# Kernel tuning notes

Measured on AMD Instinct MI355X. Metric: run time of the kernel, lower is better.

## Reference

```python
"""Hybrid chunk-causal streaming-encoder trunk: DEPTH post-norm (DeepNorm) layers.

Each layer has two adaLN-modulated sub-layers.
  1. Token mixing: the modulated stream h feeds ONE combined input projection whose
     columns are split among three parallel head groups and the branch gates:
       A  differential attention (4 heads, two softmax maps per head, learned lambda,
          block-causal chunk mask, no positional encoding)
       B  forgetting attention (4 heads, FoX cumulative log-forget-gate logit bias,
          per-frame causal, no other positional encoding)
       C  multi-scale retention (4 heads, per-head decay, rotary angles,
          chunkwise-recurrent form, swish output gate)
     Each branch is projected to D_MODEL, merged with per-channel sigmoid gates
     (one per branch), then one output projection.
  2. Channel mixing: gated MLP with causal depthwise conv (width 3) before GELU.
  After each sub-layer: x <- LayerNorm(alpha * x + gate_c * sublayer(modulate(x, c))).
Inputs: x (BATCH, SEQ, D_MODEL) float32, c (BATCH, D_MODEL) float32, plus weights.
Output: (BATCH, SEQ, D_MODEL).
"""
import math
import jax, jax.numpy as jnp
from jax import lax
import numpy as np

D_MODEL = 1024
BATCH = 2
SEQ = 8192
DEPTH = 4

CHUNK = 64
QBLK = 128
A_HEADS = 4
A_DQK = 64
A_DV = 2 * A_DQK
B_HEADS = 4
B_DH = 128
C_HEADS = 4
C_DK = 128
C_DV = 256
ROPE_BASE = 10000.0
N_BRANCH = 3
D_FF = 2816
CONV_W = 3
LN_EPS = 1e-5
ALPHA = (2 * DEPTH) ** 0.25
BETA = (8 * DEPTH) ** -0.25

SPLITS = (A_HEADS * 2 * A_DQK, A_HEADS * 2 * A_DQK, A_HEADS * A_DV,
          B_HEADS * B_DH, B_HEADS * B_DH, B_HEADS * B_DH, B_HEADS,
          C_HEADS * C_DK, C_HEADS * C_DK, C_HEADS * C_DV, C_HEADS * C_DV,
          N_BRANCH * D_MODEL)
D_IN = int(sum(SPLITS))
SPLIT_IDX = tuple(int(v) for v in np.cumsum(SPLITS)[:-1])


def _layernorm(x, g, b):
    xf = x.astype(jnp.float32)
    mu = jnp.mean(xf, -1, keepdims=True)
    var = jnp.mean(jnp.square(xf - mu), -1, keepdims=True)
    return ((xf - mu) * lax.rsqrt(var + LN_EPS) * g + b).astype(x.dtype)


def _head_rmsnorm(o, g):
    of = o.astype(jnp.float32)
    of = of * lax.rsqrt(jnp.mean(jnp.square(of), -1, keepdims=True) + LN_EPS)
    return of * g.reshape(o.shape[2], o.shape[3])


def _head_groupnorm(o, g):
    of = o.astype(jnp.float32)
    mu = jnp.mean(of, -1, keepdims=True)
    var = jnp.mean(jnp.square(of - mu), -1, keepdims=True)
    return (of - mu) * lax.rsqrt(var + LN_EPS) * g.reshape(o.shape[2], o.shape[3])


def _query_blocks(t):
    t = t.reshape((t.shape[0], t.shape[1] // QBLK, QBLK) + t.shape[2:])
    return jnp.moveaxis(t, 1, 0)


def _merge_blocks(o):
    o = jnp.moveaxis(o, 0, 1)
    return o.reshape((o.shape[0], o.shape[1] * o.shape[2]) + o.shape[3:])


def _diff_attention(q, k, v, lam):
    S_ = q.shape[1]
    scale = A_DQK ** -0.5
    k_chunk = jnp.arange(S_) // CHUNK

    def block(args):
        qb, i = args
        s = jnp.einsum('bqhmd,bkhmd->bhmqk', qb, k).astype(jnp.float32) * scale
        q_chunk = (i * QBLK + jnp.arange(QBLK)) // CHUNK
        mask = k_chunk[None, :] <= q_chunk[:, None]
        p = jax.nn.softmax(jnp.where(mask, s, -jnp.inf), axis=-1)
        a = p[:, :, 0] - lam * p[:, :, 1]
        return jnp.einsum('bhqk,bkhe->bqhe', a.astype(v.dtype), v)

    o = lax.map(block, (_query_blocks(q), jnp.arange(S_ // QBLK)))
    return _merge_blocks(o)


def _forgetting_attention(q, k, v, log_f):
    S_ = q.shape[1]
    scale = B_DH ** -0.5
    F = jnp.cumsum(log_f, axis=1)
    Fk = jnp.transpose(F, (0, 2, 1))[:, :, None, :]
    pos = jnp.arange(S_)

    def block(args):
        qb, Fq, i = args
        s = jnp.einsum('bqhd,bkhd->bhqk', qb, k).astype(jnp.float32) * scale
        s = s + jnp.transpose(Fq, (0, 2, 1))[..., None] - Fk
        q_pos = i * QBLK + jnp.arange(QBLK)
        mask = pos[None, :] <= q_pos[:, None]
        p = jax.nn.softmax(jnp.where(mask, s, -jnp.inf), axis=-1)
        return jnp.einsum('bhqk,bkhd->bqhd', p.astype(v.dtype), v)

    o = lax.map(block, (_query_blocks(q), _query_blocks(F), jnp.arange(S_ // QBLK)))
    return _merge_blocks(o)


def _rotary(t, pos):
    half = t.shape[-1] // 2
    inv = 1.0 / (ROPE_BASE ** jnp.linspace(0.0, 1.0, half, dtype=jnp.float32))
    ang = pos.astype(jnp.float32)[:, None] * inv[None, :]
    cos, sin = jnp.cos(ang)[None, :, None, :], jnp.sin(ang)[None, :, None, :]
    tf = t.astype(jnp.float32)
    t1, t2 = tf[..., :half], tf[..., half:]
    return jnp.concatenate([t1 * cos - t2 * sin, t1 * sin + t2 * cos], axis=-1)


def _retention(q, k, v):
    B_, S_ = q.shape[0], q.shape[1]
    nc = S_ // CHUNK
    log_gamma = jnp.log(1.0 - 2.0 ** (-5.0 - jnp.arange(C_HEADS, dtype=jnp.float32)))
    pos = jnp.arange(S_)
    qc = _rotary(q, pos).reshape(B_, nc, CHUNK, C_HEADS, C_DK)
    kc = (_rotary(k, pos) * C_DK ** -0.5).reshape(B_, nc, CHUNK, C_HEADS, C_DK)
    vc = v.astype(jnp.float32).reshape(B_, nc, CHUNK, C_HEADS, C_DV)
    i = jnp.arange(CHUNK, dtype=jnp.float32)
    diff = i[:, None] - i[None, :]
    dmask = jnp.where(diff >= 0, jnp.exp(log_gamma[:, None, None] * jnp.maximum(diff, 0.0)), 0.0)
    s = jnp.einsum('bnihd,bnjhd->bnhij', qc, kc) * dmask
    inner = jnp.einsum('bnhij,bnjhe->bnihe', s, vc)
    q_dec = qc * jnp.exp(log_gamma[None, :] * (i[:, None] + 1.0))[:, :, None]
    k_dec = kc * jnp.exp(log_gamma[None, :] * (CHUNK - 1.0 - i[:, None]))[:, :, None]
    chunk_decay = jnp.exp(log_gamma * CHUNK)[None, :, None, None]

    def step(R, xs):
        qd, kd, vv = xs
        cross = jnp.einsum('bihd,bhde->bihe', qd, R)
        R = chunk_decay * R + jnp.einsum('bjhd,bjhe->bhde', kd, vv)
        return R, cross

    R0 = jnp.zeros((B_, C_HEADS, C_DK, C_DV), jnp.float32)
    _, cross = lax.scan(step, R0, (jnp.moveaxis(q_dec, 1, 0), jnp.moveaxis(k_dec, 1, 0),
                                   jnp.moveaxis(vc, 1, 0)))
    o = inner + jnp.moveaxis(cross, 0, 1)
    return o.reshape(B_, S_, C_HEADS, C_DV)


def _token_mixer(h, w_in, b_in, lam, lam_init, g_diff, g_ret, w_pa, w_pb, w_pc, w_out):
    B_, S_, _ = h.shape
    z = h @ w_in + b_in
    aq, ak, av, bq, bk, bv, bf, cq, ck, cv, cg, gates = jnp.split(z, SPLIT_IDX, axis=-1)
    ya = _diff_attention(aq.reshape(B_, S_, A_HEADS, 2, A_DQK), ak.reshape(B_, S_, A_HEADS, 2, A_DQK),
                         av.reshape(B_, S_, A_HEADS, A_DV), lam)
    ya = (_head_rmsnorm(ya, g_diff) * (1.0 - lam_init)).astype(h.dtype).reshape(B_, S_, -1)
    yb = _forgetting_attention(bq.reshape(B_, S_, B_HEADS, B_DH), bk.reshape(B_, S_, B_HEADS, B_DH),
                               bv.reshape(B_, S_, B_HEADS, B_DH),
                               jax.nn.log_sigmoid(bf.astype(jnp.float32)))
    yb = yb.reshape(B_, S_, -1)
    yc = _retention(cq.reshape(B_, S_, C_HEADS, C_DK), ck.reshape(B_, S_, C_HEADS, C_DK),
                    cv.reshape(B_, S_, C_HEADS, C_DV))
    yc = _head_groupnorm(yc, g_ret).astype(h.dtype).reshape(B_, S_, -1) * jax.nn.silu(cg)
    ga, gb, gc = jnp.split(jax.nn.sigmoid(gates), N_BRANCH, axis=-1)
    m = ga * (ya @ w_pa) + gb * (yb @ w_pb) + gc * (yc @ w_pc)
    return m @ w_out


def _conv_ffn(h, w_up, w_conv, b_conv, w_down):
    S_ = h.shape[1]
    u, g = jnp.split(h @ w_up, 2, axis=-1)
    up = jnp.pad(u, ((0, 0), (CONV_W - 1, 0), (0, 0)))
    conv = b_conv + up[:, 0:S_] * w_conv[0]
    for j in range(1, CONV_W):
        conv = conv + up[:, j:j + S_] * w_conv[j]
    return (jax.nn.gelu(conv, approximate=False) * g) @ w_down


def setup_inputs(seed: int = 0) -> dict:
    key = jax.random.key(seed)
    ks = jax.random.split(key, 24)
    nrm = lambda k, shape, s: jax.random.normal(k, shape, jnp.float32) * s
    D = D_MODEL
    return {
        "x": nrm(ks[0], (BATCH, SEQ, D), 1.0),
        "c": nrm(ks[1], (BATCH, D), 1.0),
        "w_ada": nrm(ks[2], (DEPTH, D, 6 * D), D ** -0.5),
        "b_ada": nrm(ks[3], (DEPTH, 6 * D), 0.02),
        "w_in": nrm(ks[4], (DEPTH, D, D_IN), D ** -0.5),
        "b_in": nrm(ks[5], (DEPTH, D_IN), 0.02),
        "lam_q1": nrm(ks[6], (DEPTH, A_DQK), 0.1),
        "lam_k1": nrm(ks[7], (DEPTH, A_DQK), 0.1),
        "lam_q2": nrm(ks[8], (DEPTH, A_DQK), 0.1),
        "lam_k2": nrm(ks[9], (DEPTH, A_DQK), 0.1),
        "g_diff": 1.0 + nrm(ks[10], (DEPTH, A_HEADS * A_DV), 0.02),
        "g_ret": 1.0 + nrm(ks[11], (DEPTH, C_HEADS * C_DV), 0.02),
        "w_pa": nrm(ks[12], (DEPTH, A_HEADS * A_DV, D), (A_HEADS * A_DV) ** -0.5),
        "w_pb": nrm(ks[13], (DEPTH, B_HEADS * B_DH, D), (B_HEADS * B_DH) ** -0.5),
        "w_pc": nrm(ks[14], (DEPTH, C_HEADS * C_DV, D), (C_HEADS * C_DV) ** -0.5),
        "w_out": nrm(ks[15], (DEPTH, D, D), BETA * D ** -0.5),
        "ln_g": 1.0 + nrm(ks[16], (DEPTH, 2, D), 0.02),
        "ln_b": nrm(ks[17], (DEPTH, 2, D), 0.02),
        "w_up": nrm(ks[18], (DEPTH, D, 2 * D_FF), D ** -0.5),
        "w_conv": nrm(ks[19], (DEPTH, CONV_W, D_FF), CONV_W ** -0.5),
        "b_conv": nrm(ks[20], (DEPTH, D_FF), 0.02),
        "w_down": nrm(ks[21], (DEPTH, D_FF, D), BETA * D_FF ** -0.5),
    }


def reference(x, c, w_ada, b_ada, w_in, b_in, lam_q1, lam_k1, lam_q2, lam_k2, g_diff, g_ret,
              w_pa, w_pb, w_pc, w_out, ln_g, ln_b, w_up, w_conv, b_conv, w_down):
    c_act = jax.nn.silu(c)
    for l in range(DEPTH):
        mod = c_act @ w_ada[l] + b_ada[l]
        sh1, sc1, gt1, sh2, sc2, gt2 = [m[:, None, :] for m in jnp.split(mod, 6, axis=-1)]
        lam_init = 0.8 - 0.6 * math.exp(-0.3 * l)
        lam = (jnp.exp(jnp.sum(lam_q1[l].astype(jnp.float32) * lam_k1[l].astype(jnp.float32)))
               - jnp.exp(jnp.sum(lam_q2[l].astype(jnp.float32) * lam_k2[l].astype(jnp.float32)))
               + lam_init)
        h = x * (1.0 + sc1) + sh1
        y = _token_mixer(h, w_in[l], b_in[l], lam, lam_init, g_diff[l], g_ret[l],
                         w_pa[l], w_pb[l], w_pc[l], w_out[l])
        x = _layernorm(ALPHA * x + gt1 * y, ln_g[l, 0], ln_b[l, 0])
        h = x * (1.0 + sc2) + sh2
        y = _conv_ffn(h, w_up[l], w_conv[l], b_conv[l], w_down[l])
        x = _layernorm(ALPHA * x + gt2 * y, ln_g[l, 1], ln_b[l, 1])
    return x
```

## Files before the change

kernel.hip:

```cpp
#include <hip/hip_runtime.h>
#include <hip/hip_cooperative_groups.h>
#include <cstdio>
#include <cstdint>
namespace cg = cooperative_groups;

typedef unsigned short bf16_t;
typedef short bf16x8 __attribute__((ext_vector_type(8)));
typedef float f32x4 __attribute__((ext_vector_type(4)));

constexpr int Dm = 1024, NB = 2, S = 8192, T = NB * S, DEPTH = 4, DFF = 2816, DIN = 9220, NIN = 9216;
constexpr float LN_EPS = 1e-5f;
constexpr float LOG2E = 1.4426950408889634f;
#define ALPHA_F 1.681792830507429f

#define DI __device__ __forceinline__
DI int otid() { int t = threadIdx.x; asm volatile("" : "+v"(t)); return t; }
DI int obid() { int b = blockIdx.x; asm volatile("" : "+s"(b)); return b; }

typedef __bf16 hbf2 __attribute__((ext_vector_type(2)));
typedef float f32x2 __attribute__((ext_vector_type(2)));
DI bf16_t f2bf(float x) { return __builtin_bit_cast(unsigned short, (__bf16)x); }
DI float bf2f(bf16_t v) { return __uint_as_float(((unsigned)v) << 16); }
DI float bflo(unsigned w) { return __uint_as_float(w << 16); }
DI float bfhi(unsigned w) { return __uint_as_float(w & 0xffff0000u); }
DI unsigned pack2(float a, float b) { f32x2 v = {a, b}; return __builtin_bit_cast(unsigned, __builtin_convertvector(v, hbf2)); }

struct Params {
    const float *x, *c, *w_ada, *b_ada, *w_in, *b_in, *lq1, *lk1, *lq2, *lk2, *g_diff, *g_ret, *w_pa, *w_pb, *w_pc, *w_out, *ln_g, *ln_b, *w_up, *w_conv, *b_conv, *w_down;
    float* out;
    unsigned* ctr; unsigned* bar;
    float *mod, *lamv, *wf, *binp, *cstab, *xbuf, *vbuf, *logf, *F, *oc;
    bf16_t *WinT, *WpaT, *WpbT, *WpcT, *WoutT, *WupT, *WdownT;
    bf16_t *h, *qa, *ka, *vta, *qb, *kb, *vtb, *cq, *ck, *cv, *cg, *gates, *oa, *yb, *ya, *yc, *ug, *act, *ckT, *kv;
};

#define LDS_BARRIER() do { asm volatile("s_waitcnt lgkmcnt(0)" ::: "memory"); __builtin_amdgcn_s_barrier(); asm volatile("" ::: "memory"); } while (0)
constexpr int BM = 128, BN = 128, BK = 64, LDP = BK + 8;
constexpr int SMEM_BYTES = 2 * (BM + BN) * LDP * 2;

DI int win_map(int n) {
    if (n < 3072) return n;
    if (n < 4096) { int r = n - 3072; int seg = r >> 9; r &= 511; int head = r >> 7; int c = r & 127; return 3076 + seg * 512 + head * 128 + (c >> 1) + 64 * (c & 1); }
    return n + 4;
}

DI void convert_tile(const float* __restrict__ src, int ldsrc, bf16_t* __restrict__ dst, int K, int tiles_n, int tile, int kind, float* lds) {
    const int tn = tile % tiles_n, tk = tile / tiles_n;
    const int tx = otid() & 63, ty = otid() >> 6;
    const int n = tn * 64 + tx;
    const int sn = kind == 1 ? win_map(n) : n;
    __syncthreads();
#pragma unroll 4
    for (int r = 0; r < 16; ++r) {
        const int kk = ty * 16 + r;
        lds[kk * 65 + tx] = src[(size_t)(tk * 64 + kk) * ldsrc + sn];
    }
    __syncthreads();
#pragma unroll 4
    for (int r = 0; r < 16; ++r) {
        const int nn = ty * 16 + r;
        dst[(size_t)(tn * 64 + nn) * K + tk * 64 + tx] = f2bf(lds[tx * 65 + nn]);
    }
}

DI void convert_layer(const Params& p, int l, float* lds) {
    const int n_in = 16 * 144, n_pa = 8 * 16, n_pb = 8 * 16, n_pc = 16 * 16, n_out = 16 * 16, n_up = 16 * 88, n_dn = 44 * 16;
    const int total = n_in + n_pa + n_pb + n_pc + n_out + n_up + n_dn;
    for (int it = obid(); it < total; it += gridDim.x) {
        int t = it;
        if (t < n_in) { convert_tile(p.w_in + (size_t)l * Dm * DIN, DIN, p.WinT, 1024, 144, t, 1, lds); continue; } t -= n_in;
        if (t < n_pa) { convert_tile(p.w_pa + (size_t)l * 512 * Dm, Dm, p.WpaT, 512, 16, t, 0, lds); continue; } t -= n_pa;
        if (t < n_pb) { convert_tile(p.w_pb + (size_t)l * 512 * Dm, Dm, p.WpbT, 512, 16, t, 0, lds); continue; } t -= n_pb;
        if (t < n_pc) { convert_tile(p.w_pc + (size_t)l * 1024 * Dm, Dm, p.WpcT, 1024, 16, t, 0, lds); continue; } t -= n_pc;
        if (t < n_out) { convert_tile(p.w_out + (size_t)l * Dm * Dm, Dm, p.WoutT, 1024, 16, t, 0, lds); continue; } t -= n_out;
        if (t < n_up) { convert_tile(p.w_up + (size_t)l * Dm * 2 * DFF, 2 * DFF, p.WupT, 1024, 88, t, 0, lds); continue; } t -= n_up;
        convert_tile(p.w_down + (size_t)l * DFF * Dm, Dm, p.WdownT, DFF, 16, t, 0, lds);
    }
    const int gtid = obid() * blockDim.x + otid(), gsz = gridDim.x * blockDim.x;
    for (int i = gtid; i < NIN; i += gsz) p.binp[i] = p.b_in[(size_t)l * DIN + win_map(i)];
    for (int i = gtid; i < 4096; i += gsz) { const int k = i >> 2, hh = i & 3; p.wf[i] = p.w_in[(size_t)l * Dm * DIN + (size_t)k * DIN + 3072 + hh]; }
    for (int i = gtid; i < 4; i += gsz) p.wf[4096 + i] = p.b_in[(size_t)l * DIN + 3072 + i];
}

DI float ex2(float x) { return __builtin_amdgcn_exp2f(x); }
DI float lg2gamma(int hd) { return hd == 0 ? -0.04580368961312479f : hd == 1 ? -0.02272007650008353f : hd == 2 ? -0.011315313227834146f : -0.005646563141142063f; }
DI float silu_f(float v) { return v / (1.f + __expf(-v)); }
DI float sigmoid_f(float v) { return 1.f / (1.f + __expf(-v)); }

DI void phase0_misc(const Params& p, float* lds) {
    for (int it = obid(); it < DEPTH * 96; it += gridDim.x) {
        const int l = it / 96, jb = it % 96;
        const int tx = otid() & 63, ks = otid() >> 6;
        const int j = jb * 64 + tx;
        const float* w = p.w_ada + (size_t)l * Dm * 6144 + j;
        float a0 = 0.f, a1 = 0.f;
#pragma unroll 8
        for (int k = ks * 256; k < ks * 256 + 256; ++k) {
            const float wv = w[(size_t)k * 6144];
            a0 += silu_f(p.c[k]) * wv; a1 += silu_f(p.c[Dm + k]) * wv;
        }
        __syncthreads();
        lds[(ks * 64 + tx) * 2] = a0; lds[(ks * 64 + tx) * 2 + 1] = a1;
        __syncthreads();
        if (ks == 0) {
            float s0 = 0.f, s1 = 0.f;
            for (int q = 0; q < 4; ++q) { s0 += lds[(q * 64 + tx) * 2]; s1 += lds[(q * 64 + tx) * 2 + 1]; }
            const float bb = p.b_ada[(size_t)l * 6144 + j];
            p.mod[((size_t)l * 2 + 0) * 6144 + j] = s0 + bb;
            p.mod[((size_t)l * 2 + 1) * 6144 + j] = s1 + bb;
        }
    }
    const int gtid = obid() * blockDim.x + otid(), gsz = gridDim.x * blockDim.x;
    if (gtid < 64) p.ctr[gtid] = 0u;
    if (obid() == 0 && otid() < 64 * DEPTH) {
        const int l = otid() >> 6, ln = otid() & 63;
        float a = p.lq1[l * 64 + ln] * p.lk1[l * 64 + ln], b = p.lq2[l * 64 + ln] * p.lk2[l * 64 + ln];
        for (int o = 32; o; o >>= 1) { a += __shfl_xor(a, o); b += __shfl_xor(b, o); }
        if (ln == 0) { const float li = 0.8f - 0.6f * expf(-0.3f * (float)l); p.lamv[2 * l] = expf(a) - expf(b) + li; p.lamv[2 * l + 1] = li; }
    }
}

DI void row_phase(const Params& p, const float* __restrict__ src, bool do_ln, const float* __restrict__ lng, const float* __restrict__ lnb,
                  float* __restrict__ xdst, const float* __restrict__ modl  , int sh_off, int sc_off, bool want_h, bool want_logf) {
    const int lane = otid() & 63, wv = otid() >> 6;
    for (int row = obid() * 4 + wv; row < T; row += gridDim.x * 4) {
        const int b = row / S;
        const float* sp = src + (size_t)row * Dm;
        f32x4 v[4];
#pragma unroll
        for (int i = 0; i < 4; ++i) v[i] = *(const f32x4*)(sp + i * 256 + lane * 4);
        if (do_ln) {
            float s = 0.f;
#pragma unroll
            for (int i = 0; i < 4; ++i) s += (v[i][0] + v[i][1]) + (v[i][2] + v[i][3]);
            for (int o = 32; o; o >>= 1) s += __shfl_xor(s, o);
            const float mu = s * (1.f / 1024.f);
            float q = 0.f;
#pragma unroll
            for (int i = 0; i < 4; ++i) { f32x4 d = v[i] - mu; q += (d[0] * d[0] + d[1] * d[1]) + (d[2] * d[2] + d[3] * d[3]); }
            for (int o = 32; o; o >>= 1) q += __shfl_xor(q, o);
            const float rstd = rsqrtf(q * (1.f / 1024.f) + LN_EPS);
#pragma unroll
            for (int i = 0; i < 4; ++i) {
                const f32x4 g = *(const f32x4*)(lng + i * 256 + lane * 4), bb = *(const f32x4*)(lnb + i * 256 + lane * 4);
                v[i] = (v[i] - mu) * rstd * g + bb;
            }
        }
        if (xdst) {
#pragma unroll
            for (int i = 0; i < 4; ++i) *(f32x4*)(xdst + (size_t)row * Dm + i * 256 + lane * 4) = v[i];
        }
        if (want_h) {
            const float* mb = modl + (size_t)b * 6144;
            float d0 = 0.f, d1 = 0.f, d2 = 0.f, d3 = 0.f;
#pragma unroll
            for (int i = 0; i < 4; ++i) {
                const int c0 = i * 256 + lane * 4;
                const f32x4 sc = *(const f32x4*)(mb + sc_off + c0), sh = *(const f32x4*)(mb + sh_off + c0);
                const f32x4 hv = v[i] * (1.f + sc) + sh;
                uint2 w; w.x = pack2(hv[0], hv[1]); w.y = pack2(hv[2], hv[3]);
                *(uint2*)(p.h + (size_t)row * Dm + c0) = w;
                if (want_logf) {
#pragma unroll
                    for (int j = 0; j < 4; ++j) {
                        const f32x4 wf = *(const f32x4*)(p.wf + (c0 + j) * 4);
                        d0 += hv[j] * wf[0]; d1 += hv[j] * wf[1]; d2 += hv[j] * wf[2]; d3 += hv[j] * wf[3];
                    }
                }
            }
            if (want_logf) {
                for (int o = 32; o; o >>= 1) { d0 += __shfl_xor(d0, o); d1 += __shfl_xor(d1, o); d2 += __shfl_xor(d2, o); d3 += __shfl_xor(d3, o); }
                if (lane < 4) {
                    float z = (lane == 0 ? d0 : lane == 1 ? d1 : lane == 2 ? d2 : d3) + p.wf[4096 + lane];
                    const float ls = fminf(z, 0.f) - log1pf(__expf(-fabsf(z)));
                    p.logf[(size_t)row * 4 + lane] = ls * LOG2E;
                }
            }
// ... 149 lines not shown
    G3_LOAD(0);
    G3_STORE(0);
    LDS_BARRIER();
    const int nk = K / BK2;
    for (int kt = 0; kt < nk; ++kt) {
        const int cur = kt & 1;
        const bool more = kt + 1 < nk;
        if (more) G3_LOAD((kt + 1) * BK2);
        const bf16_t* ca = sa + cur * BM2 * LDP2 + (wr * 128 + fr) * LDP2 + fq * 8;
        const bf16_t* cb = sb + cur * BN * LDP2 + (wc * 64 + fr) * LDP2 + fq * 8;
        bf16x8 af[8], bfr[4];
#pragma unroll
        for (int m = 0; m < 8; ++m) af[m] = *(const bf16x8*)(ca + m * 16 * LDP2);
#pragma unroll
        for (int n = 0; n < 4; ++n) bfr[n] = *(const bf16x8*)(cb + n * 16 * LDP2);
#pragma unroll
        for (int m = 0; m < 8; ++m)
#pragma unroll
            for (int n = 0; n < 4; ++n) acc[m][n] = __builtin_amdgcn_mfma_f32_16x16x32_bf16(bfr[n], af[m], acc[m][n], 0, 0, 0);
        if (more) G3_STORE(cur ^ 1);
        LDS_BARRIER();
    }
#undef G3_LOAD
#undef G3_STORE
}
DI void zero_acc8(f32x4 (&acc)[8][4]) {
#pragma unroll
    for (int m = 0; m < 8; ++m)
#pragma unroll
        for (int n = 0; n < 4; ++n) acc[m][n] = (f32x4){0.f, 0.f, 0.f, 0.f};
}
DI void st4_wt(bf16_t* dst, f32x4 v) { const unsigned long long w = (unsigned long long)pack2(v[0], v[1]) | ((unsigned long long)pack2(v[2], v[3]) << 32); __hip_atomic_store((unsigned long long*)dst, w, __ATOMIC_RELAXED, __HIP_MEMORY_SCOPE_AGENT); }
DI void st4(bf16_t* dst, f32x4 v) { uint2 w; w.x = pack2(v[0], v[1]); w.y = pack2(v[2], v[3]); *(uint2*)dst = w; }

DI void st8(bf16_t* dst, f32x4 a, f32x4 b) { uint4 w; w.x = pack2(a[0], a[1]); w.y = pack2(a[2], a[3]); w.z = pack2(b[0], b[1]); w.w = pack2(b[2], b[3]); *(uint4*)dst = w; }
DI f32x4 rot4(f32x4 v, int s, int i0) {
    const float a0 = (float)s * ex2(-(float)i0 * 0.21091607f), a1 = (float)s * ex2(-(float)(i0 + 1) * 0.21091607f);
    float r0 = a0 * 0.15915494309189535f, r1 = a1 * 0.15915494309189535f;
    r0 -= floorf(r0); r1 -= floorf(r1);
    float c0_ = __builtin_amdgcn_cosf(r0), s0_ = __builtin_amdgcn_sinf(r0), c1_ = __builtin_amdgcn_cosf(r1), s1_ = __builtin_amdgcn_sinf(r1);
    asm volatile("s_nop 15\n\ts_nop 15" : "+v"(c0_), "+v"(s0_), "+v"(c1_), "+v"(s1_));
    f32x4 o; o[0] = v[0] * c0_ - v[1] * s0_; o[1] = v[0] * s0_ + v[1] * c0_; o[2] = v[2] * c1_ - v[3] * s1_; o[3] = v[2] * s1_ + v[3] * c1_;
    return o;
}
DI void epi_inproj(const Params& p, int row, int col, f32x4 v0, f32x4 v1) {
    v0 += *(const f32x4*)(p.binp + col); v1 += *(const f32x4*)(p.binp + col + 4);
    const int b = row / S, s = row % S;
    if (col < 512) { st8(p.qa + (size_t)row * 512 + col, v0 * (0.125f * LOG2E), v1 * (0.125f * LOG2E)); }
    else if (col < 1024) { st8(p.ka + (size_t)row * 512 + (col - 512), v0, v1); }
    else if (col < 1536) { const int c = col - 1024, hh = c >> 7, e = c & 127; bf16_t* d = p.vta + ((size_t)(b * 4 + hh) * 128 + e) * S + s;
#pragma unroll
        for (int j = 0; j < 4; ++j) { d[(size_t)j * S] = f2bf(v0[j]); d[(size_t)(j + 4) * S] = f2bf(v1[j]); } }
    else if (col < 2048) { st8(p.qb + (size_t)row * 512 + (col - 1536), v0 * (0.08838834764831845f * LOG2E), v1 * (0.08838834764831845f * LOG2E)); }
    else if (col < 2560) { st8(p.kb + (size_t)row * 512 + (col - 2048), v0, v1); }
    else if (col < 3072) { const int c = col - 2560, hh = c >> 7, e = c & 127; bf16_t* d = p.vtb + ((size_t)(b * 4 + hh) * 128 + e) * S + s;
#pragma unroll
        for (int j = 0; j < 4; ++j) { d[(size_t)j * S] = f2bf(v0[j]); d[(size_t)(j + 4) * S] = f2bf(v1[j]); } }
    else if (col < 4096) {
        const int r = col - 3072, seg = r >> 9, c = r & 511, cc = c & 127, i0 = cc >> 1, hd = c >> 7;
        f32x4 o0 = rot4(v0, s, i0), o1 = rot4(v1, s, i0 + 2);
        const float lg = lg2gamma(hd);
        const int ic = s & 63;
        float e1_ = ex2(lg * (float)(ic + 1)), e2_ = ex2(-lg * (float)(ic + 1)), e3_ = ex2(lg * (float)(63 - ic));
        asm volatile("s_nop 15\n\ts_nop 15" : "+v"(e1_), "+v"(e2_), "+v"(e3_));
        if (seg == 0) st8(p.cq + (size_t)row * 512 + c, o0 * e1_, o1 * e1_);
        else {
            o0 = o0 * 0.08838834764831845f; o1 = o1 * 0.08838834764831845f;
            st8(p.ck + (size_t)row * 512 + c, o0 * e2_, o1 * e2_);
            const f32x4 d0 = o0 * e3_, d1 = o1 * e3_;
            bf16_t* d = p.ckT + ((size_t)(b * 4 + hd) * 128 + cc) * S + s;
#pragma unroll
            for (int j = 0; j < 4; ++j) { d[(size_t)j * S] = f2bf(d0[j]); d[(size_t)(j + 4) * S] = f2bf(d1[j]); }
        }
    }
    else if (col < 5120) { const int c = col - 4096; bf16_t* d = p.cv + ((size_t)b * 1024 + c) * S + s;
#pragma unroll
        for (int j = 0; j < 4; ++j) { d[(size_t)j * S] = f2bf(v0[j]); d[(size_t)(j + 4) * S] = f2bf(v1[j]); } }
    else if (col < 6144) { f32x4 o0, o1; for (int j = 0; j < 4; ++j) { o0[j] = silu_f(v0[j]); o1[j] = silu_f(v1[j]); } st8(p.cg + (size_t)row * 1024 + (col - 5120), o0, o1); }
    else { f32x4 o0, o1; for (int j = 0; j < 4; ++j) { o0[j] = sigmoid_f(v0[j]); o1[j] = sigmoid_f(v1[j]); } st8(p.gates + (size_t)row * 3072 + (col - 6144), o0, o1); }
}

DI void phase_inproj(const Params& p, bf16_t* sm) {
    const int nM = T / BM2, nN = NIN / BN;
    const int lane = otid() & 63, wid = otid() >> 6, wr = wid >> 1, wc = wid & 1;
    for (int tile = obid(); tile < nM * nN; tile += gridDim.x) {
        int mt, nt; tile_coords(tile, nM, nN, mt, nt);
        f32x4 acc[8][4]; zero_acc8(acc);
        gemm_kloop3(p.h + (size_t)mt * BM2 * Dm, Dm, p.WinT + (size_t)nt * BN * Dm, Dm, Dm, acc, sm);
#pragma unroll
        for (int m = 0; m < 8; ++m)
#pragma unroll
            for (int n2 = 0; n2 < 2; ++n2) epi_inproj(p, mt * BM2 + wr * 128 + m * 16 + (lane & 15), nt * BN + wc * 64 + (lane >> 4) * 16 + n2 * 8, acc[m][2 * n2], acc[m][2 * n2 + 1]);
    }
}

DI void phase_branch(const Params& p, bf16_t* sm) {
    const int nM = T / BM, nN = Dm / BN;
    const int lane = otid() & 63, wid = otid() >> 6, wr = wid >> 1, wc = wid & 1;
    for (int tile = obid(); tile < nM * nN; tile += gridDim.x) {
        int mt, nt; tile_coords(tile, nM, nN, mt, nt);
        f32x4 tot[4][4]; zero_acc(tot);
#pragma unroll 1
        for (int br = 0; br < 3; ++br) {
            const bf16_t* A = br == 0 ? p.ya : br == 1 ? p.yb : p.yc;
            const bf16_t* W = br == 0 ? p.WpaT : br == 1 ? p.WpbT : p.WpcT;
            const int K = br == 2 ? 1024 : 512;
            f32x4 acc[4][4]; zero_acc(acc);
// ... 157 lines not shown
                const uint4 vv = vr[i];
                acc[8 * i] += w * bflo(vv.x); acc[8 * i + 1] += w * bfhi(vv.x); acc[8 * i + 2] += w * bflo(vv.y); acc[8 * i + 3] += w * bfhi(vv.y);
                acc[8 * i + 4] += w * bflo(vv.z); acc[8 * i + 5] += w * bfhi(vv.z); acc[8 * i + 6] += w * bflo(vv.w); acc[8 * i + 7] += w * bfhi(vv.w);
            }
        } else {
            const bf16_t* vt = (MODE == 0 ? p.vta + ((size_t)(b * 4 + (hh >> 1)) * 128 + sl * SW) * S : p.vtb + ((size_t)(b * 4 + hh) * 128 + sl * SW) * S) + s;
#pragma unroll
            for (int i = 0; i < SW; ++i) { acc[i] = acc[i] * corr + w * bf2f(*vt); vt += S; asm volatile("" : "+v"(vt)); }
        }
    }
    if (MODE == 2) {
        float* o = p.oc + tq * 1024 + hh * 256 + sl * SW;
#pragma unroll
        for (int i = 0; i < SW / 4; ++i) *(f32x4*)(o + 4 * i) = (f32x4){acc[4 * i], acc[4 * i + 1], acc[4 * i + 2], acc[4 * i + 3]};
    } else {
        const float inv = 1.f / lsum;
        bf16_t* o = (MODE == 0 ? p.oa + tq * 1024 + hh * 128 : p.yb + tq * 512 + hh * 128) + sl * SW;
#pragma unroll
        for (int i = 0; i < SW / 8; ++i) {
            uint4 w4; w4.x = pack2(acc[8 * i] * inv, acc[8 * i + 1] * inv); w4.y = pack2(acc[8 * i + 2] * inv, acc[8 * i + 3] * inv);
            w4.z = pack2(acc[8 * i + 4] * inv, acc[8 * i + 5] * inv); w4.w = pack2(acc[8 * i + 6] * inv, acc[8 * i + 7] * inv);
            ((uint4*)o)[i] = w4;
        }
    }
}


typedef float f32x16 __attribute__((ext_vector_type(16)));
DI bf16x8 pack8(float a0, float a1, float a2, float a3, float a4, float a5, float a6, float a7) {
    typedef unsigned u32x4 __attribute__((ext_vector_type(4)));
    u32x4 w; w[0] = pack2(a0, a1); w[1] = pack2(a2, a3); w[2] = pack2(a4, a5); w[3] = pack2(a6, a7);
    return __builtin_bit_cast(bf16x8, w);
}

template <int MODE>
DI void flash_item(const Params& p, int b, int hh, int qi, unsigned char* smem) {
    constexpr int D = MODE == 0 ? 64 : 128, KST = D + 8, VST = 68, KS = D / 16;
    constexpr int KBYTES = 64 * KST * 2, VBYTES = 128 * VST * 2, BUFB = KBYTES + VBYTES + 256;
    constexpr int NKC = D / 32, CPR = D / 8;
    const int tid = otid(), lane = tid & 63, w = tid >> 6, r = lane & 31, hf = lane >> 5;
    const int q0 = qi * 128 + w * 32;
    const size_t tq = (size_t)b * S + q0 + r;
    bf16x8 qf[KS];
    {
        const bf16_t* qptr = (MODE == 0 ? p.qa + tq * 512 + hh * 64 : p.qb + tq * 512 + hh * 128) + hf * 8;
#pragma unroll
        for (int ks = 0; ks < KS; ++ks) qf[ks] = *(const bf16x8*)(qptr + ks * 16);
    }
    const float* fbase = p.F + (size_t)(b * 4 + (MODE == 1 ? hh : 0)) * S;
    float Fq = 0.f; if (MODE == 1) Fq = fbase[q0 + r];
    const bf16_t* kbase = MODE == 0 ? p.ka + (size_t)b * S * 512 + hh * 64 : p.kb + (size_t)b * S * 512 + hh * 128;
    const bf16_t* vbase = MODE == 0 ? p.vta + (size_t)(b * 4 + (hh >> 1)) * 128 * S : p.vtb + (size_t)(b * 4 + hh) * 128 * S;
    const int ntiles = 2 * qi + 2, wlast = 2 * qi + (w >> 1);
    uint4 kr[NKC], vr[4]; f32x4 frg = {0.f, 0.f, 0.f, 0.f};
#define FL_GLOAD(j) do { \
        _Pragma("unroll") for (int i_ = 0; i_ < NKC; ++i_) { const int c_ = tid + 256 * i_; kr[i_] = *(const uint4*)(kbase + (size_t)(64 * (j) + c_ / CPR) * 512 + (c_ % CPR) * 8); } \
        _Pragma("unroll") for (int i_ = 0; i_ < 4; ++i_) { const int c_ = tid + 256 * i_; vr[i_] = *(const uint4*)(vbase + (size_t)(c_ >> 3) * S + 64 * (j) + (c_ & 7) * 8); } \
        if (MODE == 1 && tid < 16) frg = *(const f32x4*)(fbase + 64 * (j) + tid * 4); } while (0)
#define FL_SSTORE(buf) do { unsigned char* B_ = smem + (buf) * BUFB; \
        _Pragma("unroll") for (int i_ = 0; i_ < NKC; ++i_) { const int c_ = tid + 256 * i_; *(uint4*)(B_ + ((c_ / CPR) * KST + (c_ % CPR) * 8) * 2) = kr[i_]; } \
        _Pragma("unroll") for (int i_ = 0; i_ < 4; ++i_) { const int c_ = tid + 256 * i_; uint2* d_ = (uint2*)(B_ + KBYTES + ((c_ >> 3) * VST + (c_ & 7) * 8) * 2); d_[0] = make_uint2(vr[i_].x, vr[i_].y); d_[1] = make_uint2(vr[i_].z, vr[i_].w); } \
        if (MODE == 1 && tid < 16) *(f32x4*)(B_ + KBYTES + VBYTES + tid * 16) = frg; } while (0)
    FL_GLOAD(MODE == 1 ? ntiles - 1 : 0);
    FL_SSTORE(0);
    LDS_BARRIER();
    f32x16 acc[4];
#pragma unroll
    for (int eb = 0; eb < 4; ++eb)
#pragma unroll
        for (int i = 0; i < 16; ++i) acc[eb][i] = 0.f;
    float mrun = -INFINITY, lsum = 0.f;
    for (int it = 0; it < ntiles; ++it) {
        const int j = MODE == 1 ? ntiles - 1 - it : it;
        const bool more = it + 1 < ntiles;
        if (more) FL_GLOAD(MODE == 1 ? j - 1 : j + 1);
        if (j <= wlast) {
            const unsigned char* B = smem + (it & 1) * BUFB;
            f32x16 st[2];
#pragma unroll
            for (int kb = 0; kb < 2; ++kb) {
#pragma unroll
                for (int i = 0; i < 16; ++i) st[kb][i] = 0.f;
#pragma unroll
                for (int ks = 0; ks < KS; ++ks) {
                    const bf16x8 a = *(const bf16x8*)(B + ((kb * 32 + r) * KST + ks * 16 + hf * 8) * 2);
                    st[kb] = __builtin_amdgcn_mfma_f32_32x32x16_bf16(a, qf[ks], st[kb], 0, 0, 0);
                }
            }
            if (MODE == 1) {
                const float* Fl = (const float*)(B + KBYTES + VBYTES);
#pragma unroll
                for (int kb = 0; kb < 2; ++kb)
#pragma unroll
                    for (int g = 0; g < 4; ++g) {
                        const f32x4 fk = *(const f32x4*)(Fl + kb * 32 + 8 * g + 4 * hf);
#pragma unroll
                        for (int jj = 0; jj < 4; ++jj) st[kb][4 * g + jj] += Fq - fk[jj];
                    }
                if (j >= 2 * qi) {
                    const int qabs = q0 + r;
#pragma unroll
                    for (int kb = 0; kb < 2; ++kb)
#pragma unroll
                        for (int g = 0; g < 4; ++g)
#pragma unroll
                            for (int jj = 0; jj < 4; ++jj) { const int key = 64 * j + kb * 32 + 8 * g + 4 * hf + jj; if (key > qabs) st[kb][4 * g + jj] = -INFINITY; }
                }
            }
            float mt = st[0][0];
#pragma unroll
            for (int i = 1; i < 16; ++i) mt = fmaxf(mt, st[0][i]);
#pragma unroll
            for (int i = 0; i < 16; ++i) mt = fmaxf(mt, st[1][i]);
            mt = fmaxf(mt, __shfl_xor(mt, 32));
            if (!(MODE == 1 && __all(mt < mrun - 40.0f))) {
            const float mn = fmaxf(mrun, mt);
            const float corr = ex2(mrun - mn);
            mrun = mn; lsum *= corr;
#pragma unroll
            for (int kb = 0; kb < 2; ++kb)
#pragma unroll
                for (int i = 0; i < 16; ++i) { const float pv = ex2(st[kb][i] - mn); st[kb][i] = pv; lsum += pv; }
#pragma unroll
            for (int eb = 0; eb < 4; ++eb) acc[eb] *= corr;
#pragma unroll
            for (int kb = 0; kb < 2; ++kb)
#pragma unroll
                for (int s2 = 0; s2 < 2; ++s2) {
                    const bf16x8 pf = pack8(st[kb][8 * s2], st[kb][8 * s2 + 1], st[kb][8 * s2 + 2], st[kb][8 * s2 + 3], st[kb][8 * s2 + 4], st[kb][8 * s2 + 5], st[kb][8 * s2 + 6], st[kb][8 * s2 + 7]);
#pragma unroll
                    for (int eb = 0; eb < 4; ++eb) {
                        const unsigned char* vp = B + KBYTES + ((eb * 32 + r) * VST + kb * 32 + 16 * s2 + 4 * hf) * 2;
                        const uint2 lo = *(const uint2*)vp, hi = *(const uint2*)(vp + 16);
                        typedef unsigned u32x4 __attribute__((ext_vector_type(4)));
                        u32x4 av; av[0] = lo.x; av[1] = lo.y; av[2] = hi.x; av[3] = hi.y;
                        acc[eb] = __builtin_amdgcn_mfma_f32_32x32x16_bf16(__builtin_bit_cast(bf16x8, av), pf, acc[eb], 0, 0, 0);
                    }
                }
            }
        }
        if (more) FL_SSTORE((it + 1) & 1);
        LDS_BARRIER();
    }
#undef FL_GLOAD
#undef FL_SSTORE
    const float inv = 1.f / (lsum + __shfl_xor(lsum, 32));
    bf16_t* o = MODE == 0 ? p.oa + tq * 1024 + hh * 128 : p.yb + tq * 512 + hh * 128;
#pragma unroll
    for (int eb = 0; eb < 4; ++eb)
#pragma unroll
        for (int g = 0; g < 4; ++g) {
            f32x4 v = {acc[eb][4 * g] * inv, acc[eb][4 * g + 1] * inv, acc[eb][4 * g + 2] * inv, acc[eb][4 * g + 3] * inv};
            st4(o + eb * 32 + 8 * g + 4 * hf, v);
        }
}


DI void ret_state_item(const Params& p, int item) {
    const int n = item & 127, bh = item >> 7;
    const int tid = otid(), lane = tid & 63, w = tid >> 6, r = lane & 31, hf = lane >> 5;
    const bf16_t* kt = p.ckT + (size_t)bh * 128 * S + n * 64 + hf * 8;
    const bf16_t* vt = p.cv + ((size_t)bh * 256 + w * 64) * S + n * 64 + hf * 8;
    f32x16 acc[4][2];
#pragma unroll
    for (int a = 0; a < 4; ++a)
#pragma unroll
        for (int c = 0; c < 2; ++c)
#pragma unroll
            for (int i = 0; i < 16; ++i) acc[a][c][i] = 0.f;
#pragma unroll
    for (int s4 = 0; s4 < 4; ++s4) {
        bf16x8 af[4], bfr[2];
#pragma unroll
        for (int a = 0; a < 4; ++a) af[a] = *(const bf16x8*)(kt + (size_t)(a * 32 + r) * S + s4 * 16);
#pragma unroll
        for (int c = 0; c < 2; ++c) bfr[c] = *(const bf16x8*)(vt + (size_t)(c * 32 + r) * S + s4 * 16);
#pragma unroll
        for (int a = 0; a < 4; ++a)
#pragma unroll
            for (int c = 0; c < 2; ++c) acc[a][c] = __builtin_amdgcn_mfma_f32_32x32x16_bf16(af[a], bfr[c], acc[a][c], 0, 0, 0);
    }
    bf16_t* o = p.kv + ((size_t)(bh * 128 + n) * 256 + w * 64) * 128;
#pragma unroll
    for (int a = 0; a < 4; ++a)
#pragma unroll
        for (int c = 0; c < 2; ++c)
#pragma unroll
            for (int g = 0; g < 4; ++g) {
                f32x4 v = {acc[a][c][4 * g], acc[a][c][4 * g + 1], acc[a][c][4 * g + 2], acc[a][c][4 * g + 3]};
                st4_wt(o + (size_t)(c * 32 + r) * 128 + a * 32 + 8 * g + 4 * hf, v);
            }
}

DI void ret_scan(const Params& p) {
    const int gtid = obid() * 256 + otid(), gsz = gridDim.x * 256;
    for (int e = gtid; e < 8 * 8192; e += gsz) {
        const int bh = e >> 13, pi = e & 8191, hd = bh & 3;
        const float dec = ex2(64.0f * lg2gamma(hd));
// ... 232 lines not shown
        phase_inproj(p, sm);
        GSYNC();
        phase_mixers(p, l, smem);
        GSYNC();
        phase_post(p, l);
        ret_scan(p);
        GSYNC();
        for (int it = obid(); it < 1024; it += gridDim.x) ret_out_item(p, l, it, smem);
        GSYNC();
        phase_branch(p, sm);
        GSYNC();
        phase_gemm_res(p, p.h, 1024, p.WoutT, xcur, modl, 2048, sm);
        GSYNC();
        row_phase(p, p.vbuf, true, p.ln_g + (size_t)(l * 2) * Dm, p.ln_b + (size_t)(l * 2) * Dm, p.xbuf, modl, 3072, 4096, true, false);
        GSYNC();
        phase_up(p, sm);
        GSYNC();
        phase_conv(p, l);
        GSYNC();
        phase_gemm_res(p, p.act, DFF, p.WdownT, p.xbuf, modl, 5120, sm);
        GSYNC();
        if (l + 1 < DEPTH) {
            convert_layer(p, l + 1, smf);
            GSYNC();
            row_phase(p, p.vbuf, true, p.ln_g + (size_t)(l * 2 + 1) * Dm, p.ln_b + (size_t)(l * 2 + 1) * Dm, p.xbuf, modl + 2 * 6144, 0, 1024, true, true);
            GSYNC();
        } else {
            row_phase(p, p.vbuf, true, p.ln_g + (size_t)(l * 2 + 1) * Dm, p.ln_b + (size_t)(l * 2 + 1) * Dm, p.out, modl, 0, 1024, false, false);
        }
    }
}

extern "C" void kernel_launch(void* const* d_in, const int* in_sizes, int n_in, void* d_out, int out_size, void* d_ws, size_t ws_size, hipStream_t stream) {
    static int grid_blocks = 0;
    if (!grid_blocks) {
        int dev = 0, cus = 0, per_cu = 0;
        hipGetDevice(&dev);
        hipDeviceGetAttribute(&cus, hipDeviceAttributeMultiprocessorCount, dev);
        hipOccupancyMaxActiveBlocksPerMultiprocessor(&per_cu, fwd_kernel, 256, 0);
        if (per_cu > 2) per_cu = 2;
        if (per_cu < 1) per_cu = 1;
        grid_blocks = cus * per_cu;
    }
    Params p{};
    const float** ins = (const float**)&p.x;
    for (int i = 0; i < 22; ++i) ins[i] = (const float*)d_in[i];
    p.out = (float*)d_out;
    char* w = (char*)d_ws; size_t off = 0;
    auto take = [&](size_t bytes) { char* r = w + off; off += (bytes + 255) & ~(size_t)255; return r; };
    const size_t MB = 1u << 20;
    p.mod = (float*)take((size_t)DEPTH * 2 * 6144 * 4);
    p.lamv = (float*)take(256);
    p.ctr = (unsigned*)take(256);
    p.bar = (unsigned*)take((size_t)(1 + 1024) * 128);
    p.wf = (float*)take(4100 * 4);
    p.binp = (float*)take(NIN * 4);
    p.cstab = (float*)take((size_t)S * 64 * 2 * 4);
    p.logf = (float*)take((size_t)T * 4 * 4);
    p.F = (float*)take((size_t)T * 4 * 4);
    p.WinT = (bf16_t*)take((size_t)NIN * 1024 * 2);
    p.WpaT = (bf16_t*)take((size_t)1024 * 512 * 2);
    p.WpbT = (bf16_t*)take((size_t)1024 * 512 * 2);
    p.WpcT = (bf16_t*)take((size_t)1024 * 1024 * 2);
    p.WoutT = (bf16_t*)take((size_t)1024 * 1024 * 2);
    p.WupT = (bf16_t*)take((size_t)2 * DFF * 1024 * 2);
    p.WdownT = (bf16_t*)take((size_t)1024 * DFF * 2);
    p.xbuf = (float*)take((size_t)T * Dm * 4);
    p.h = (bf16_t*)take((size_t)T * Dm * 2);
    const size_t offA = off;
    p.qa = (bf16_t*)take((size_t)T * 512 * 2); p.ka = (bf16_t*)take((size_t)T * 512 * 2); p.vta = (bf16_t*)take((size_t)T * 512 * 2);
    p.qb = (bf16_t*)take((size_t)T * 512 * 2); p.kb = (bf16_t*)take((size_t)T * 512 * 2); p.vtb = (bf16_t*)take((size_t)T * 512 * 2);
    p.cq = (bf16_t*)take((size_t)T * 512 * 2); p.ck = (bf16_t*)take((size_t)T * 512 * 2);
    p.cv = (bf16_t*)take((size_t)T * 1024 * 2); p.cg = (bf16_t*)take((size_t)T * 1024 * 2);
    p.gates = (bf16_t*)take((size_t)T * 3072 * 2);
    const size_t endA = off;
    p.ug = (bf16_t*)(w + offA);
    p.act = (bf16_t*)(w + offA + (size_t)T * 2 * DFF * 2);
    const size_t offB = endA;
    off = offB;
    p.vbuf = (float*)(w + offB);
    p.oa = p.h;
    p.yb = (bf16_t*)take((size_t)T * 512 * 2);
    p.kv = (bf16_t*)take((size_t)8 * 128 * 256 * 128 * 2);
    p.ckT = (bf16_t*)take((size_t)T * 512 * 2);
    p.ya = (bf16_t*)take((size_t)T * 512 * 2);
    p.yc = (bf16_t*)take((size_t)T * 1024 * 2);
    if (off > ws_size || (size_t)T * 2 * DFF * 2 + (size_t)T * DFF * 2 > endA - offA) {
        fprintf(stderr, "kernel_launch: workspace too small: need %zu MB have %zu MB\n", off / MB, ws_size / MB);
        return;
    }
    (void)hipMemsetAsync(p.bar, 0, (size_t)(1 + 1024) * 128, stream);
    void* args[] = {&p};
    hipError_t e = hipLaunchCooperativeKernel((void*)fwd_kernel, dim3(grid_blocks), dim3(256), args, 0, stream);
    if (e != hipSuccess) fprintf(stderr, "cooperative launch failed: %s (grid %d)\n", hipGetErrorString(e), grid_blocks);
}
```

Baseline: 9.784 ms.

## Early-exit forgetting-attention KV loop using Cauchy-Schwarz bound on logits

During the input projection epilogue, per-head maximum squared key norms are accumulated with atomicMax into a small buffer. The forgetting-attention loop walks key tiles from newest to oldest. It bounds the remaining logits as |q|·max|k| plus the forget-gate bias, and stops once every wave's bound falls more than 40 below its running max. The K/V staging registers are also rewritten as scalars instead of arrays. This trades atomics and reductions for skipping far-past tiles whose softmax weight underflows. Exactness relies on the bound being conservative, and the result is approximate at about the exp(-40) level.

After: 9.117 ms. 6.8% less time.

```diff
diff --git a/kernel.hip b/kernel.hip
--- a/kernel.hip
+++ b/kernel.hip
@@ -28,7 +28,7 @@
 struct Params {
     const float *x, *c, *w_ada, *b_ada, *w_in, *b_in, *lq1, *lk1, *lq2, *lk2, *g_diff, *g_ret, *w_pa, *w_pb, *w_pc, *w_out, *ln_g, *ln_b, *w_up, *w_conv, *b_conv, *w_down;
     float* out;
-    unsigned* ctr; unsigned* bar;
+    unsigned* ctr; unsigned* bar; unsigned* kn;
     float *mod, *lamv, *wf, *binp, *cstab, *xbuf, *vbuf, *logf, *F, *oc;
     bf16_t *WinT, *WpaT, *WpbT, *WpcT, *WoutT, *WupT, *WdownT;
     bf16_t *h, *qa, *ka, *vta, *qb, *kb, *vtb, *cq, *ck, *cv, *cg, *gates, *oa, *yb, *ya, *yc, *ug, *act, *ckT, *kv;
@@ -123,6 +123,7 @@
 DI void row_phase(const Params& p, const float* __restrict__ src, bool do_ln, const float* __restrict__ lng, const float* __restrict__ lnb,
                   float* __restrict__ xdst, const float* __restrict__ modl  , int sh_off, int sc_off, bool want_h, bool want_logf) {
     const int lane = otid() & 63, wv = otid() >> 6;
+    if (want_logf && obid() == 0 && otid() < 32) p.kn[otid()] = 0u;
     for (int row = obid() * 4 + wv; row < T; row += gridDim.x * 4) {
         const int b = row / S;
         const float* sp = src + (size_t)row * Dm;
@@ -378,7 +379,17 @@
 #pragma unroll
         for (int j = 0; j < 4; ++j) { d[(size_t)j * S] = f2bf(v0[j]); d[(size_t)(j + 4) * S] = f2bf(v1[j]); } }
     else if (col < 2048) { st8(p.qb + (size_t)row * 512 + (col - 1536), v0 * (0.08838834764831845f * LOG2E), v1 * (0.08838834764831845f * LOG2E)); }
-    else if (col < 2560) { st8(p.kb + (size_t)row * 512 + (col - 2048), v0, v1); }
+    else if (col < 2560) {
+        st8(p.kb + (size_t)row * 512 + (col - 2048), v0, v1);
+        float ss = 0.f;
+#pragma unroll
+        for (int j = 0; j < 4; ++j) { const float x0 = bf2f(f2bf(v0[j])), x1 = bf2f(f2bf(v1[j])); ss += x0 * x0 + x1 * x1; }
+        ss += __shfl_xor(ss, 16); ss += __shfl_xor(ss, 32);
+#pragma unroll
+        for (int o = 8; o; o >>= 1) ss = fmaxf(ss, __shfl_xor(ss, o));
+        const int c = col - 2048, grp = ((c >> 6) & 1) * 2 + ((c >> 3) & 1);
+        if ((otid() & 63) == 0) atomicMax(p.kn + (b * 4 + (c >> 7)) * 4 + grp, __float_as_uint(ss));
+    }
     else if (col < 3072) { const int c = col - 2560, hh = c >> 7, e = c & 127; bf16_t* d = p.vtb + ((size_t)(b * 4 + hh) * 128 + e) * S + s;
 #pragma unroll
         for (int j = 0; j < 4; ++j) { d[(size_t)j * S] = f2bf(v0[j]); d[(size_t)(j + 4) * S] = f2bf(v1[j]); } }
@@ -642,14 +653,16 @@
     const bf16_t* kbase = MODE == 0 ? p.ka + (size_t)b * S * 512 + hh * 64 : p.kb + (size_t)b * S * 512 + hh * 128;
     const bf16_t* vbase = MODE == 0 ? p.vta + (size_t)(b * 4 + (hh >> 1)) * 128 * S : p.vtb + (size_t)(b * 4 + hh) * 128 * S;
     const int ntiles = 2 * qi + 2, wlast = 2 * qi + (w >> 1);
-    uint4 kr[NKC], vr[4]; f32x4 frg = {0.f, 0.f, 0.f, 0.f};
-#define FL_GLOAD(j) do { \
-        _Pragma("unroll") for (int i_ = 0; i_ < NKC; ++i_) { const int c_ = tid + 256 * i_; kr[i_] = *(const uint4*)(kbase + (size_t)(64 * (j) + c_ / CPR) * 512 + (c_ % CPR) * 8); } \
-        _Pragma("unroll") for (int i_ = 0; i_ < 4; ++i_) { const int c_ = tid + 256 * i_; vr[i_] = *(const uint4*)(vbase + (size_t)(c_ >> 3) * S + 64 * (j) + (c_ & 7) * 8); } \
-        if (MODE == 1 && tid < 16) frg = *(const f32x4*)(fbase + 64 * (j) + tid * 4); } while (0)
-#define FL_SSTORE(buf) do { unsigned char* B_ = smem + (buf) * BUFB; \
-        _Pragma("unroll") for (int i_ = 0; i_ < NKC; ++i_) { const int c_ = tid + 256 * i_; *(uint4*)(B_ + ((c_ / CPR) * KST + (c_ % CPR) * 8) * 2) = kr[i_]; } \
-        _Pragma("unroll") for (int i_ = 0; i_ < 4; ++i_) { const int c_ = tid + 256 * i_; uint2* d_ = (uint2*)(B_ + KBYTES + ((c_ >> 3) * VST + (c_ & 7) * 8) * 2); d_[0] = make_uint2(vr[i_].x, vr[i_].y); d_[1] = make_uint2(vr[i_].z, vr[i_].w); } \
+    uint4 kr0 = make_uint4(0, 0, 0, 0), kr1 = kr0, kr2 = kr0, kr3 = kr0, vr0 = kr0, vr1 = kr0, vr2 = kr0, vr3 = kr0; f32x4 frg = {0.f, 0.f, 0.f, 0.f};
+#define FL_K(i_, jx) (*(const uint4*)(kbase + (size_t)(64 * (jx) + (tid + 256 * (i_)) / CPR) * 512 + ((tid + 256 * (i_)) % CPR) * 8))
+#define FL_V(i_, jx) (*(const uint4*)(vbase + (size_t)((tid + 256 * (i_)) >> 3) * S + 64 * (jx) + ((tid + 256 * (i_)) & 7) * 8))
+#define FL_GLOAD(jx) do { kr0 = FL_K(0, jx); kr1 = FL_K(1, jx); if (NKC == 4) { kr2 = FL_K(2, jx); kr3 = FL_K(3, jx); } \
+        vr0 = FL_V(0, jx); vr1 = FL_V(1, jx); vr2 = FL_V(2, jx); vr3 = FL_V(3, jx); \
+        if (MODE == 1 && tid < 16) frg = *(const f32x4*)(fbase + 64 * (jx) + tid * 4); } while (0)
+#define FL_KS(i_, reg) (*(uint4*)(B_ + (((tid + 256 * (i_)) / CPR) * KST + ((tid + 256 * (i_)) % CPR) * 8) * 2) = (reg))
+#define FL_VS(i_, reg) do { uint2* d_ = (uint2*)(B_ + KBYTES + (((tid + 256 * (i_)) >> 3) * VST + ((tid + 256 * (i_)) & 7) * 8) * 2); d_[0] = make_uint2((reg).x, (reg).y); d_[1] = make_uint2((reg).z, (reg).w); } while (0)
+#define FL_SSTORE(buf) do { unsigned char* B_ = smem + (buf) * BUFB; FL_KS(0, kr0); FL_KS(1, kr1); if (NKC == 4) { FL_KS(2, kr2); FL_KS(3, kr3); } \
+        FL_VS(0, vr0); FL_VS(1, vr1); FL_VS(2, vr2); FL_VS(3, vr3); \
         if (MODE == 1 && tid < 16) *(f32x4*)(B_ + KBYTES + VBYTES + tid * 16) = frg; } while (0)
     FL_GLOAD(MODE == 1 ? ntiles - 1 : 0);
     FL_SSTORE(0);
@@ -660,6 +673,23 @@
 #pragma unroll
         for (int i = 0; i < 16; ++i) acc[eb][i] = 0.f;
     float mrun = -INFINITY, lsum = 0.f;
+    unsigned* donef = (unsigned*)(smem + SMEM_BYTES - 64);
+    float qk_bound = 0.f, Fq0 = 0.f;
+    if (MODE == 1) {
+        float qs = 0.f;
+#pragma unroll
+        for (int ks = 0; ks < KS; ++ks)
+#pragma unroll
+            for (int e = 0; e < 8; ++e) { const float x = bf2f((bf16_t)qf[ks][e]); qs += x * x; }
+        qs += __shfl_xor(qs, 32);
+#pragma unroll
+        for (int o = 16; o; o >>= 1) qs = fmaxf(qs, __shfl_xor(qs, o));
+        const unsigned* kn = p.kn + (b * 4 + hh) * 4;
+        const float k2 = __uint_as_float(kn[0]) + __uint_as_float(kn[1]) + __uint_as_float(kn[2]) + __uint_as_float(kn[3]);
+        qk_bound = sqrtf(qs) * sqrtf(k2) * 1.0001f + 1e-3f;
+        Fq0 = __shfl(Fq, 0);
+        if (lane == 0) donef[w] = 0u;
+    }
     for (int it = 0; it < ntiles; ++it) {
         const int j = MODE == 1 ? ntiles - 1 - it : it;
         const bool more = it + 1 < ntiles;
@@ -729,11 +759,23 @@
                 }
             }
         }
+        if (MODE == 1 && j <= wlast) {
+            const float* Fl0 = (const float*)(smem + (it & 1) * BUFB + KBYTES + VBYTES);
+            float mmin = mrun;
+#pragma unroll
+            for (int o = 16; o; o >>= 1) mmin = fminf(mmin, __shfl_xor(mmin, o));
+            if (lane == 0 && qk_bound + (Fq0 - Fl0[0]) < mmin - 40.0f) donef[w] = 1u;
+        }
         if (more) FL_SSTORE((it + 1) & 1);
         LDS_BARRIER();
+        if (MODE == 1 && (donef[0] & donef[1] & donef[2] & donef[3])) break;
     }
 #undef FL_GLOAD
 #undef FL_SSTORE
+#undef FL_K
+#undef FL_V
+#undef FL_KS
+#undef FL_VS
     const float inv = 1.f / (lsum + __shfl_xor(lsum, 32));
     bf16_t* o = MODE == 0 ? p.oa + tq * 1024 + hh * 128 : p.yb + tq * 512 + hh * 128;
 #pragma unroll
@@ -1072,6 +1114,7 @@
     p.mod = (float*)take((size_t)DEPTH * 2 * 6144 * 4);
     p.lamv = (float*)take(256);
     p.ctr = (unsigned*)take(256);
+    p.kn = (unsigned*)take(256);
     p.bar = (unsigned*)take((size_t)(1 + 1024) * 128);
     p.wf = (float*)take(4100 * 4);
     p.binp = (float*)take(NIN * 4);
```
